# Optimization experiments

Measured on AMD Instinct MI355X. Metric: run time of the kernel, lower is better.

The kernel has to match this reference:

```python
"""Two-layer hybrid streaming encoder step (interleaved short-conv / multi-head latent attention).

Layer i uses token mixer (i mod 2): even layers = gated short convolution (LFM2 style),
odd layers = multi-head latent attention (DeepSeek-V3 style). Each branch carries a
Mamba-style SiLU gate path from its input projection; there is no separate channel mixer.
Pre-RMSNorm before every sub-layer, plain residual adds, one final RMSNorm.
All mixing is chunk-causal with CHUNK = 64 (the conv is strictly causal).

Inputs:
  x_prompt     (BATCH, SEQ, D_MODEL)          first SEQ frames of BATCH new streams (positions 0..SEQ-1)
  x_sample     (DEC_BATCH, DEC_SEQ, D_MODEL)  next frames of running streams (positions PAST_LEN..)
  state_conv   (N_CONV_LAYERS, DEC_BATCH, CONV_WIDTH-1, D_MODEL)  last conv-input rows
  cache_ckv    (N_MLA_LAYERS, DEC_BATCH, PAST_LEN, KV_LORA_RANK)  normalised KV latents
  cache_krope  (N_MLA_LAYERS, DEC_BATCH, PAST_LEN, QK_ROPE_DIM)   rotated decoupled rope keys
  + weights.
Outputs (tuple):
  y_prompt            (BATCH, SEQ, D_MODEL)
  y_sample            (DEC_BATCH, DEC_SEQ, D_MODEL)
  new_conv_prompt     (N_CONV_LAYERS, BATCH, CONV_WIDTH-1, D_MODEL)
  new_ckv_prompt      (N_MLA_LAYERS, BATCH, SEQ, KV_LORA_RANK)
  new_krope_prompt    (N_MLA_LAYERS, BATCH, SEQ, QK_ROPE_DIM)
  new_conv_sample     (N_CONV_LAYERS, DEC_BATCH, CONV_WIDTH-1, D_MODEL)
  new_ckv_sample      (N_MLA_LAYERS, DEC_BATCH, DEC_SEQ, KV_LORA_RANK)
  new_krope_sample    (N_MLA_LAYERS, DEC_BATCH, DEC_SEQ, QK_ROPE_DIM)
"""
import jax, jax.numpy as jnp
from jax import lax

D_MODEL = 1024
BATCH = 4
SEQ = 8192
DEPTH = 2
DEC_BATCH = 8
DEC_SEQ = 64
PAST_LEN = 4096

CHUNK = 64
N_MIXERS = 2
N_CONV_LAYERS = (DEPTH + 1) // 2
N_MLA_LAYERS = DEPTH // 2
CONV_WIDTH = 3
CONV_DIM = D_MODEL
N_HEADS = 16
QK_NOPE_DIM = 64
QK_ROPE_DIM = 32
V_HEAD_DIM = 64
QK_DIM = QK_NOPE_DIM + QK_ROPE_DIM
Q_LORA_RANK = 256
KV_LORA_RANK = 128
MLA_GATE_DIM = N_HEADS * V_HEAD_DIM
MLA_IN_DIM = Q_LORA_RANK + KV_LORA_RANK + QK_ROPE_DIM + MLA_GATE_DIM
ROPE_THETA = 10000.0
Q_BLOCK = 128
EPS = 1e-6
SM_SCALE = QK_DIM ** -0.5
NEG_INF = -1e30


def rms_norm(x, g):
    xf = x.astype(jnp.float32)
    y = xf * lax.rsqrt(jnp.mean(xf * xf, axis=-1, keepdims=True) + EPS)
    return (y * g.astype(jnp.float32)).astype(x.dtype)


def rope_cos_sin(pos):
    inv = 1.0 / (ROPE_THETA ** (jnp.arange(0, QK_ROPE_DIM, 2, dtype=jnp.float32) / QK_ROPE_DIM))
    ang = pos.astype(jnp.float32)[:, None] * inv[None, :]
    return jnp.cos(ang), jnp.sin(ang)


def apply_rope(x, cos, sin):
    xf = x.astype(jnp.float32)
    x1, x2 = xf[..., :QK_ROPE_DIM // 2], xf[..., QK_ROPE_DIM // 2:]
    out = jnp.concatenate([x1 * cos - x2 * sin, x2 * cos + x1 * sin], axis=-1)
    return out.astype(x.dtype)


def short_conv_mixer(h, conv_prev, w_in, conv_w, w_out):
    T = h.shape[1]
    b_gate, c_gate, xv, z = jnp.split(h @ w_in, 4, axis=-1)
    u = c_gate * xv
    up = jnp.concatenate([conv_prev.astype(u.dtype), u], axis=1)
    conv = up[:, 0:T] * conv_w[0]
    for k in range(1, CONV_WIDTH):
        conv = conv + up[:, k:k + T] * conv_w[k]
    y = (jax.nn.silu(z) * b_gate * conv) @ w_out
    return y, up[:, -(CONV_WIDTH - 1):]


def mla_project(h, pos, w_in, q_norm_g, w_qb, kv_norm_g):
    B, T, _ = h.shape
    p = h @ w_in
    q_lat = p[..., :Q_LORA_RANK]
    kv_lat = p[..., Q_LORA_RANK:Q_LORA_RANK + KV_LORA_RANK]
    k_rope = p[..., Q_LORA_RANK + KV_LORA_RANK:Q_LORA_RANK + KV_LORA_RANK + QK_ROPE_DIM]
    z = p[..., Q_LORA_RANK + KV_LORA_RANK + QK_ROPE_DIM:]
    q = (rms_norm(q_lat, q_norm_g) @ w_qb).reshape(B, T, N_HEADS, QK_DIM)
    cos, sin = rope_cos_sin(pos)
    q_rope = apply_rope(q[..., QK_NOPE_DIM:], cos[:, None, :], sin[:, None, :])
    q = jnp.concatenate([q[..., :QK_NOPE_DIM], q_rope], axis=-1)
    k_rope = apply_rope(k_rope, cos, sin)
    c_kv = rms_norm(kv_lat, kv_norm_g)
    return q, c_kv, k_rope, z


def mla_expand_kv(c_kv, k_rope, w_kvb):
    B, S, _ = c_kv.shape
    kv = (c_kv @ w_kvb).reshape(B, S, N_HEADS, QK_NOPE_DIM + V_HEAD_DIM)
    k_pe = jnp.broadcast_to(k_rope[:, :, None, :].astype(kv.dtype), (B, S, N_HEADS, QK_ROPE_DIM))
    k = jnp.concatenate([kv[..., :QK_NOPE_DIM], k_pe], axis=-1)
    v = kv[..., QK_NOPE_DIM:]
    return k, v


def attend(q, k, v, mask):
    s = jnp.einsum('bqhd,bkhd->bhqk', q, k).astype(jnp.float32) * SM_SCALE
    if mask is not None:
        s = jnp.where(mask[None, None], s, NEG_INF)
    p = jax.nn.softmax(s, axis=-1).astype(v.dtype)
    return jnp.einsum('bhqk,bkhd->bqhd', p, v)


def mla_prompt_attention(q, k, v):
    B, S = q.shape[0], q.shape[1]
    k_chunk = jnp.arange(S) // CHUNK

    def block(i):
        start = i * Q_BLOCK
        qb = lax.dynamic_slice_in_dim(q, start, Q_BLOCK, axis=1)
        q_chunk = (start + jnp.arange(Q_BLOCK)) // CHUNK
        mask = k_chunk[None, :] <= q_chunk[:, None]
        return attend(qb, k, v, mask)

    o = lax.map(block, jnp.arange(S // Q_BLOCK))
    return jnp.moveaxis(o, 0, 1).reshape(B, S, N_HEADS * V_HEAD_DIM)


def setup_inputs(seed: int = 0) -> dict:
    key = jax.random.key(seed)
    ks = jax.random.split(key, 20)
    f32 = jnp.float32

    def nrm(k, shape, scale):
        return jax.random.normal(k, shape, f32) * scale

    return {
        "x_prompt": nrm(ks[0], (BATCH, SEQ, D_MODEL), 1.0),
        "x_sample": nrm(ks[1], (DEC_BATCH, DEC_SEQ, D_MODEL), 1.0),
        "state_conv": nrm(ks[2], (N_CONV_LAYERS, DEC_BATCH, CONV_WIDTH - 1, CONV_DIM), 1.0),
        "cache_ckv": nrm(ks[3], (N_MLA_LAYERS, DEC_BATCH, PAST_LEN, KV_LORA_RANK), 1.0),
        "cache_krope": nrm(ks[4], (N_MLA_LAYERS, DEC_BATCH, PAST_LEN, QK_ROPE_DIM), 1.0),
        "norm_g": 1.0 + nrm(ks[5], (DEPTH, D_MODEL), 0.05),
        "final_norm_g": 1.0 + nrm(ks[6], (D_MODEL,), 0.05),
        "conv_w_in": nrm(ks[7], (N_CONV_LAYERS, D_MODEL, 4 * CONV_DIM), D_MODEL ** -0.5),
        "conv_w": nrm(ks[8], (N_CONV_LAYERS, CONV_WIDTH, CONV_DIM), CONV_WIDTH ** -0.5),
        "conv_w_out": nrm(ks[9], (N_CONV_LAYERS, CONV_DIM, D_MODEL), CONV_DIM ** -0.5),
        "mla_w_in": nrm(ks[10], (N_MLA_LAYERS, D_MODEL, MLA_IN_DIM), D_MODEL ** -0.5),
        "mla_q_norm_g": 1.0 + nrm(ks[11], (N_MLA_LAYERS, Q_LORA_RANK), 0.05),
        "mla_w_qb": nrm(ks[12], (N_MLA_LAYERS, Q_LORA_RANK, N_HEADS * QK_DIM), Q_LORA_RANK ** -0.5),
        "mla_kv_norm_g": 1.0 + nrm(ks[13], (N_MLA_LAYERS, KV_LORA_RANK), 0.05),
        "mla_w_kvb": nrm(ks[14], (N_MLA_LAYERS, KV_LORA_RANK, N_HEADS * (QK_NOPE_DIM + V_HEAD_DIM)), KV_LORA_RANK ** -0.5),
        "mla_w_out": nrm(ks[15], (N_MLA_LAYERS, MLA_GATE_DIM, D_MODEL), MLA_GATE_DIM ** -0.5),
    }


def reference(x_prompt, x_sample, state_conv, cache_ckv, cache_krope, norm_g, final_norm_g,
              conv_w_in, conv_w, conv_w_out, mla_w_in, mla_q_norm_g, mla_w_qb,
              mla_kv_norm_g, mla_w_kvb, mla_w_out):
    xp, xs = x_prompt, x_sample
    Bp, S, _ = xp.shape
    Bs, T, _ = xs.shape
    pos_p = jnp.arange(S, dtype=jnp.int32)
    pos_s = PAST_LEN + jnp.arange(T, dtype=jnp.int32)
    conv_p_states, conv_s_states = [], []
    ckv_p_rows, krope_p_rows, ckv_s_rows, krope_s_rows = [], [], [], []

    for i in range(DEPTH):
        j = i // N_MIXERS
        hp = rms_norm(xp, norm_g[i])
        hs = rms_norm(xs, norm_g[i])
        if i % N_MIXERS == 0:
            zeros_prev = jnp.zeros((Bp, CONV_WIDTH - 1, CONV_DIM), xp.dtype)
            yp, st_p = short_conv_mixer(hp, zeros_prev, conv_w_in[j], conv_w[j], conv_w_out[j])
            ys, st_s = short_conv_mixer(hs, state_conv[j], conv_w_in[j], conv_w[j], conv_w_out[j])
            conv_p_states.append(st_p)
            conv_s_states.append(st_s)
        else:
            qp, ckv_p, kr_p, zp = mla_project(hp, pos_p, mla_w_in[j], mla_q_norm_g[j], mla_w_qb[j], mla_kv_norm_g[j])
            kp, vp = mla_expand_kv(ckv_p, kr_p, mla_w_kvb[j])
            op = mla_prompt_attention(qp, kp, vp)
            yp = (jax.nn.silu(zp) * op) @ mla_w_out[j]

            qs, ckv_s, kr_s, zs = mla_project(hs, pos_s, mla_w_in[j], mla_q_norm_g[j], mla_w_qb[j], mla_kv_norm_g[j])
            ckv_all = jnp.concatenate([cache_ckv[j].astype(ckv_s.dtype), ckv_s], axis=1)
            kr_all = jnp.concatenate([cache_krope[j].astype(kr_s.dtype), kr_s], axis=1)
            ks_, vs_ = mla_expand_kv(ckv_all, kr_all, mla_w_kvb[j])
            os_ = attend(qs, ks_, vs_, None).reshape(Bs, T, N_HEADS * V_HEAD_DIM)
            ys = (jax.nn.silu(zs) * os_) @ mla_w_out[j]

            ckv_p_rows.append(ckv_p)
            krope_p_rows.append(kr_p)
            ckv_s_rows.append(ckv_s)
            krope_s_rows.append(kr_s)
        xp = xp + yp
        xs = xs + ys

    y_prompt = rms_norm(xp, final_norm_g)
    y_sample = rms_norm(xs, final_norm_g)
    new_conv_prompt = jnp.stack(conv_p_states, axis=0)
    new_ckv_prompt = jnp.stack(ckv_p_rows, axis=0)
    new_krope_prompt = jnp.stack(krope_p_rows, axis=0)
    new_conv_sample = jnp.stack(conv_s_states, axis=0)
    new_ckv_sample = jnp.stack(ckv_s_rows, axis=0)
    new_krope_sample = jnp.stack(krope_s_rows, axis=0)
    return (y_prompt, y_sample, new_conv_prompt, new_ckv_prompt, new_krope_prompt, new_conv_sample, new_ckv_sample, new_krope_sample)
```

## Files before the change

### kernel.hip

```cpp
#include <hip/hip_runtime.h>
#include <hip/hip_bf16.h>
#include <cstdio>
#include <cstdint>
#include <cmath>

#ifndef MK_N_LAUNCHES
#define MK_N_LAUNCHES 1
#endif

constexpr int DM = 1024, SEQ = 8192, NB = 4, MP = NB * SEQ, SB = 8, ST = 64, MS = SB * ST, MT = MP + MS;
constexpr int PAST = 4096, SKV = PAST + ST, SKVP = 4224;
constexpr int NH = 16, DN = 64, DR = 32, DQK = 96, DV = 64, QL = 256, KVL = 128;
constexpr int MKV = MP + SB * PAST + MS;
constexpr int NCHUNK = MT / 64;
constexpr float EPS = 1e-6f;
constexpr float LOG2E = 1.4426950408889634f;
constexpr float C2 = 0.10206207261596577f * 1.4426950408889634f;
constexpr size_t O_YP = 0, O_YS = (size_t)MP * DM, O_CONVP = O_YS + (size_t)MS * DM, O_CKVP = O_CONVP + NB * 2 * DM, O_KRP = O_CKVP + (size_t)MP * KVL,
                 O_CONVS = O_KRP + (size_t)MP * DR, O_CKVS = O_CONVS + SB * 2 * DM, O_KRS = O_CKVS + (size_t)MS * KVL, O_END = O_KRS + (size_t)MS * DR;
static_assert(O_END == 39428096, "output size");

constexpr size_t MiB = 1u << 20;
constexpr size_t al256(size_t x) { return (x + 255) & ~(size_t)255; }
constexpr size_t WS_CTL = 0, CTL_ZERO_BYTES = 1 * MiB;
// ... 124 lines not shown
    static constexpr bool PERM = false, AFTER_DRAIN = false;
    const bf16_t* xin; bf16_t* xo; float* ssq; const float* rinv;
    __device__ __forceinline__ void operator()(const f32x4 (&acc)[2][2][4][2], const Unit& u, int wr, int wc, int fr, int fq, int only = -1) const {
        asm volatile("" : "+v"(fr), "+v"(fq));
        const unsigned col0 = (unsigned)(u.pn * BM + wc * 32 + 8 * fq), off0 = (unsigned)(u.pm * BM + wr * 64 + fr) * DM + col0;
#pragma unroll
        for (int ai = 0; ai < 2; ++ai) {
            u32x4 xi[4][2]; float riv[4];
#pragma unroll
            for (int m = 0; m < 4; ++m) { if (only >= 0 && only != ai * 4 + m) continue;
                riv[m] = rinv ? rinv[u.pm * BM + ai * HALF + wr * 64 + m * 16 + fr] : 1.f;
#pragma unroll
                for (int bj = 0; bj < 2; ++bj) xi[m][bj] = __builtin_nontemporal_load((const u32x4*)(xin + (off0 + (unsigned)((ai * HALF + m * 16) * DM + bj * HALF)))); }
#pragma unroll
            for (int m = 0; m < 4; ++m) { if (only >= 0 && only != ai * 4 + m) continue; const unsigned row = (unsigned)(u.pm * BM + ai * HALF + wr * 64 + m * 16 + fr), off = off0 + (unsigned)((ai * HALF + m * 16) * DM); float ss = 0.f; const float ri = riv[m];
#pragma unroll
                for (int bj = 0; bj < 2; ++bj) { const u32x4 x = xi[m][bj]; f32x4 a = acc[ai][bj][m][0], b = acc[ai][bj][m][1];
                    a[0] = fmaf(__uint_as_float(x.x << 16), ri, a[0]); a[1] = fmaf(__uint_as_float(x.x & 0xffff0000u), ri, a[1]); a[2] = fmaf(__uint_as_float(x.y << 16), ri, a[2]); a[3] = fmaf(__uint_as_float(x.y & 0xffff0000u), ri, a[3]);
                    b[0] = fmaf(__uint_as_float(x.z << 16), ri, b[0]); b[1] = fmaf(__uint_as_float(x.z & 0xffff0000u), ri, b[1]); b[2] = fmaf(__uint_as_float(x.w << 16), ri, b[2]); b[3] = fmaf(__uint_as_float(x.w & 0xffff0000u), ri, b[3]);
                    ss += dot4(a) + dot4(b); *(u32x4*)(xo + (off + bj * HALF)) = pack8(a, b); }
                ss += __shfl_xor(ss, 16); ss += __shfl_xor(ss, 32);
                if (fq == 0) ssq[row * 16u + u.pn * 4 + wc] = ss; }
        }
    }
};

struct EpiResidNorm {
    static constexpr bool PERM = false, AFTER_DRAIN = false;
    const bf16_t* xin; float* y; const float* gf; float* xs; PG8_LAS float* sc;
    __device__ __forceinline__ void operator()(f32x4 (&acc)[2][2][4][2], const Unit& u, int wr, int wc, int fr, int fq, int only = -1) const {
        asm volatile("" : "+v"(fr), "+v"(fq));
        const unsigned col0 = (unsigned)(u.pn * BM + wc * 32 + 8 * fq);
#pragma unroll
        for (int ai = 0; ai < 2; ++ai)
#pragma unroll
            for (int m = 0; m < 4; ++m) { if (only >= 0 && only != ai * 4 + m) continue; const int rl = ai * HALF + wr * 64 + m * 16 + fr; const unsigned off = (unsigned)(u.pm * BM + rl) * DM + col0; float ss = 0.f;
#pragma unroll
                for (int bj = 0; bj < 2; ++bj) { const u32x4 xi = __builtin_nontemporal_load((const u32x4*)(xin + (off + bj * HALF))); f32x4 a = acc[ai][bj][m][0], b = acc[ai][bj][m][1];
                    a[0] += __uint_as_float(xi.x << 16); a[1] += __uint_as_float(xi.x & 0xffff0000u); a[2] += __uint_as_float(xi.y << 16); a[3] += __uint_as_float(xi.y & 0xffff0000u);
                    b[0] += __uint_as_float(xi.z << 16); b[1] += __uint_as_float(xi.z & 0xffff0000u); b[2] += __uint_as_float(xi.w << 16); b[3] += __uint_as_float(xi.w & 0xffff0000u);
                    ss += dot4(a) + dot4(b); acc[ai][bj][m][0] = a; acc[ai][bj][m][1] = b; }
                ss += __shfl_xor(ss, 16); ss += __shfl_xor(ss, 32);
                if (fq == 0) sc[rl * 4 + wc] = ss; }
        const int t = (wr * 4 + wc) * 64 + fq * 16 + fr;
        asm volatile("s_waitcnt lgkmcnt(0)" ::: "memory"); __builtin_amdgcn_s_barrier();
        if (t < 256 && (only < 0 || only == ((t >> 7) * 4 + ((t >> 4) & 3)))) { const f32x4 q4 = *(const PG8_LAS f32x4*)(sc + t * 4);   const float mine = (q4[0] + q4[1]) + (q4[2] + q4[3]);
            float* sl = xs + ((unsigned)(u.pm * 4) * 256u + t);
            __hip_atomic_store(sl + u.pn * 256, mine, __ATOMIC_RELAXED, __HIP_MEMORY_SCOPE_AGENT);
            float v[4]; unsigned sp = 0; bool ok;
            do { ok = true;
#pragma unroll
                for (int q = 0; q < 4; ++q) v[q] = __hip_atomic_load(sl + q * 256, __ATOMIC_RELAXED, __HIP_MEMORY_SCOPE_AGENT);
#pragma unroll
                for (int q = 0; q < 4; ++q) ok = ok && (q == u.pn || __float_as_uint(v[q]) != 0xFFFFFFFFu);
            } while (!ok && ++sp < (1u << 20));
#pragma unroll
            for (int q = 0; q < 4; ++q) v[q] = (q == u.pn) ? mine : v[q];
            sc[1024 + t] = 1.0f / sqrtf(((v[0] + v[1]) + (v[2] + v[3])) * (1.0f / DM) + EPS); }
        asm volatile("s_waitcnt lgkmcnt(0)" ::: "memory"); __builtin_amdgcn_s_barrier();
#pragma unroll
        for (int ai = 0; ai < 2; ++ai)
#pragma unroll
            for (int m = 0; m < 4; ++m) { if (only >= 0 && only != ai * 4 + m) continue; const int rl = ai * HALF + wr * 64 + m * 16 + fr; const float rs = sc[1024 + rl]; float* yr = y + ((unsigned)(u.pm * BM + rl) * DM + col0);
#pragma unroll
                for (int bj = 0; bj < 2; ++bj) { const f32x4 g0 = *(const f32x4*)(gf + col0 + bj * HALF), g1 = *(const f32x4*)(gf + col0 + bj * HALF + 4);
                    *(f32x4*)(yr + bj * HALF) = acc[ai][bj][m][0] * rs * g0; *(f32x4*)(yr + bj * HALF + 4) = acc[ai][bj][m][1] * rs * g1; } }
        asm volatile("s_waitcnt lgkmcnt(0)" ::: "memory"); __builtin_amdgcn_s_barrier();
    }
};

struct EpiMlaIn {
    static constexpr bool PERM = false, AFTER_DRAIN = false;
    const float* ssq1; const float* gkv; const float* rope; bf16_t* qlat; bf16_t* ckva; bf16_t* krp; bf16_t* krs; bf16_t* sz; float* out; float* ssqkv; PG8_LAS float* sc;
    __device__ __forceinline__ void operator()(const f32x4 (&acc)[2][2][4][2], const Unit& u, int wr, int wc, int fr, int fq, int only = -1) const {
        asm volatile("" : "+v"(fr), "+v"(fq));
        float rsv[2][4];
// ... 286 lines not shown
        cur = nxt; cA = nA; cB = nB; ++ui;
        if constexpr (ALIGN_EPI) { if (wr == 1) PG8_BAR; }
    }
    PG8_WAIT_V(0);
    if constexpr (!ALIGN_EPI) { if (wr == 0) PG8_BAR; }
    PG8_BAR;
    if constexpr (Epi::AFTER_DRAIN) { E.fused(acc, cur, wr, wc, fr, fq, lds, wid, lane); S.done(cur); }
#undef PG8_SA
#undef PG8_SB
#undef PG8_STAGE
#undef PG8_LDA
#undef PG8_LDB
#undef PG8_MMA
#undef PG8_WAIT_V
#undef PG8_WAIT_L
#undef PG8_BAR
#undef PG8_SCHED
}
}
namespace att {
using bf16x8 = __attribute__((ext_vector_type(8))) short;
using s16x4  = __attribute__((ext_vector_type(4))) short;
using f32x16 = __attribute__((ext_vector_type(16))) float;
using f32x4  = __attribute__((ext_vector_type(4))) float;
using u32x4  = __attribute__((ext_vector_type(4))) unsigned;
using u32x2  = __attribute__((ext_vector_type(2))) unsigned;
typedef unsigned short bf16_t;
constexpr int NW = 8, QBLK = 32, KVBLK = 64;
constexpr int KSLOT = 12288, VSLOT = 8192, OSTP = 68, NSLOT = 4;
constexpr int L_K = 0, L_V = NSLOT * KSLOT, L_WS = L_V + NSLOT * VSLOT, L_OST = L_WS + NW * 256, L_END = L_OST + NW * 32 * OSTP * 4;
constexpr float THR = 8.f;
#define SBAR() __builtin_amdgcn_sched_barrier(0)
__device__ __forceinline__ int crow(int r, int hi) { return (r & 3) + 8 * (r >> 2) + 4 * hi; }
__device__ __forceinline__ void glds16(const void* gbase, unsigned voff, unsigned lds_dst) { unsigned keep;
  asm volatile("s_mov_b32 %0, m0\n\ts_mov_b32 m0, %3\n\ts_nop 0\n\tglobal_load_lds_dwordx4 %1, %2\n\ts_mov_b32 m0, %0" : "=&s"(keep) : "v"(voff), "s"(gbase), "s"(lds_dst) : "memory"); }
#define WAIT_BAR(N) asm volatile("s_waitcnt vmcnt(" #N ") lgkmcnt(0)\n\ts_barrier" ::: "memory")
typedef float f32x2_t __attribute__((ext_vector_type(2))); typedef __bf16 bf16x2_t __attribute__((ext_vector_type(2)));
__device__ __forceinline__ unsigned cvtpk(float lo, float hi) { f32x2_t v = {lo, hi}; bf16x2_t b = __builtin_convertvector(v, bf16x2_t); return __builtin_bit_cast(unsigned, b); }

template <bool FIRST>
__device__ __forceinline__ bool rowmax_dec(f32x16& p0, f32x16& p1, float& mhat, f32x16& negm, float& alpha) {
  float pmax = p0[0];
#pragma unroll
  for (int r = 1; r < 16; ++r) pmax = fmaxf(pmax, p0[r]);
#pragma unroll
  for (int r = 0; r < 16; ++r) pmax = fmaxf(pmax, p1[r]);
  { auto rr = __builtin_amdgcn_permlane32_swap(__float_as_uint(pmax), __float_as_uint(pmax), false, false);
    pmax = fmaxf(__uint_as_float(rr[0]), __uint_as_float(rr[1])); }
  alpha = 1.f;
  if (FIRST || __builtin_expect(__any(pmax > THR), 0)) {
    const float dl = FIRST ? pmax : fmaxf(pmax, 0.f); mhat += dl;
#pragma unroll
    for (int r = 0; r < 16; ++r) { p0[r] -= dl; p1[r] -= dl; }
#pragma unroll
    for (int r = 0; r < 16; ++r) negm[r] = -mhat;
    alpha = __builtin_amdgcn_exp2f(-dl);
    return true;
  }
  return false;
}
__device__ __forceinline__ void finishSM(f32x16& p0, f32x16& p1, float alpha, float& l_reg, bf16x8& pa0, bf16x8& pa1, bf16x8& pa2, bf16x8& pa3) {
#pragma unroll
  for (int r = 0; r < 16; ++r) p0[r] = __builtin_amdgcn_exp2f(p0[r]);
#pragma unroll
  for (int r = 0; r < 16; ++r) p1[r] = __builtin_amdgcn_exp2f(p1[r]);
  float ps = 0;
#pragma unroll
  for (int r = 0; r < 16; ++r) ps += p0[r];
// ... 35 lines not shown
  od = __builtin_amdgcn_mfma_f32_32x32x16_bf16(pa3, PK(l3, h3), od, 0, 0, 0);
#undef PK
}
struct VFrag8 { s16x4 l0, h0, l1, h1, l2, h2, l3, h3; };
__device__ __forceinline__ void pv_read0(VFrag8& f, int vb) {
  f.l0 = tr_read<v_rd_off(0, 0, 0)>(vb); f.h0 = tr_read<v_rd_off(0, 0, 1)>(vb); f.l1 = tr_read<v_rd_off(0, 1, 0)>(vb); f.h1 = tr_read<v_rd_off(0, 1, 1)>(vb);
  f.l2 = tr_read<v_rd_off(0, 2, 0)>(vb); f.h2 = tr_read<v_rd_off(0, 2, 1)>(vb); f.l3 = tr_read<v_rd_off(0, 3, 0)>(vb); f.h3 = tr_read<v_rd_off(0, 3, 1)>(vb);
}
__device__ __forceinline__ void pv_mma0(f32x16& od, const VFrag8& f, bf16x8 pa0, bf16x8 pa1, bf16x8 pa2, bf16x8 pa3) {
  asm volatile("s_waitcnt lgkmcnt(0)" ::: "memory"); SBAR();
#define PK(L, H) (bf16x8){L[0], L[1], L[2], L[3], H[0], H[1], H[2], H[3]}
  od = __builtin_amdgcn_mfma_f32_32x32x16_bf16(pa0, PK(f.l0, f.h0), od, 0, 0, 0);
  od = __builtin_amdgcn_mfma_f32_32x32x16_bf16(pa1, PK(f.l1, f.h1), od, 0, 0, 0);
  od = __builtin_amdgcn_mfma_f32_32x32x16_bf16(pa2, PK(f.l2, f.h2), od, 0, 0, 0);
  od = __builtin_amdgcn_mfma_f32_32x32x16_bf16(pa3, PK(f.l3, f.h3), od, 0, 0, 0);
#undef PK
}
__device__ __forceinline__ void pv_all(f32x16* o, int vb, bf16x8 pa0, bf16x8 pa1, bf16x8 pa2, bf16x8 pa3) {
  pv_one<0>(o[0], vb, pa0, pa1, pa2, pa3); pv_one<1>(o[1], vb, pa0, pa1, pa2, pa3);
}

__device__ __forceinline__ void attn_unit(const bool SAMPLE, const bool DRY, const bool PRE, const bf16_t* __restrict__ Qb, const bf16_t* __restrict__ Kh, const bf16_t* __restrict__ Vh, const bf16_t* __restrict__ KRh,
                                          const bf16_t* KhN, const bf16_t* VhN, const bf16_t* KRhN, const bf16_t* QbN, const bool SAMPLE_N, bf16_t* G, int NT, int visb, char* lds) {
  int tid_ = threadIdx.x; asm volatile("" : "+v"(tid_));
  const int tid = tid_, wid = __builtin_amdgcn_readfirstlane(tid >> 6), lane = tid & 63, r32 = lane & 31, hi = lane >> 5;
  char* V_lds = lds + L_V; char* K_lds = lds + L_K;
  float* ws = (float*)(lds + L_WS) + wid * 64; float* li_l = ws; float* al_l = ws + 32;
  float* ost = (float*)(lds + L_OST) + wid * 32 * OSTP;
  const unsigned lds0 = (unsigned)(uintptr_t)lds;
  const int wq = SAMPLE ? (wid & 1) : wid, vis = SAMPLE ? visb : visb + (wid >> 1);
  const unsigned lo = (unsigned)(wid * 1024 + lane * 16), lor = (unsigned)(wid * 512 + (lane & 31) * 16);
  const unsigned kdst = lds0 + L_K + wid * 1024, rdst = lds0 + L_K + 8 * 1024 + wid * 512, vdst = lds0 + L_V + wid * 1024;
#define DMA_K(t, slot) do { const unsigned t_ = (unsigned)(t); glds16((const char*)Kh + (size_t)t_ * 8192u, lo, (unsigned)__builtin_amdgcn_readfirstlane(kdst + (slot))); \
    if (lane < 32) glds16((const char*)KRh + (size_t)t_ * 4096u, lor, (unsigned)__builtin_amdgcn_readfirstlane(rdst + (slot))); } while (0)
#define DMA_V(t, slot) glds16((const char*)Vh + (size_t)(unsigned)(t) * 8192u, lo, (unsigned)__builtin_amdgcn_readfirstlane(vdst + (slot) / 3 * 2))
#define SLOTK(t) ((((unsigned)(t)) & (NSLOT - 1)) * KSLOT)
#define ISSUE_PAIR(j_, FULL) do { if ((FULL) || (j_) + 2 < NT) DMA_K((j_) + 2, SLOTK((j_) + 2)); if ((FULL) || (j_) + 3 < NT) DMA_K((j_) + 3, SLOTK((j_) + 3)); \
    if ((FULL) || (j_) + 1 < NT) DMA_V((j_) + 1, SLOTK((j_) + 1)); if ((FULL) || (j_) + 2 < NT) DMA_V((j_) + 2, SLOTK((j_) + 2)); } while (0)
  if (!PRE) { DMA_K(0, 0); DMA_V(0, 0); DMA_K(1, KSLOT); DMA_K(2, 2 * KSLOT); }
  if (SAMPLE && wid >= 2) {
    asm volatile("s_waitcnt vmcnt(0)" ::: "memory"); WAIT_BAR(0);
    DMA_V(1, SLOTK(1)); WAIT_BAR(0);
    for (int j = 1; j + 1 < NT; j += 2) { ISSUE_PAIR(j, false); WAIT_BAR(0); }
    WAIT_BAR(0);
    if (KhN) { const unsigned t0_ = 0u; (void)t0_;
      glds16((const char*)KhN, lo, (unsigned)__builtin_amdgcn_readfirstlane(kdst)); if (lane < 32) glds16((const char*)KRhN, lor, (unsigned)__builtin_amdgcn_readfirstlane(rdst));
      glds16((const char*)VhN, lo, (unsigned)__builtin_amdgcn_readfirstlane(vdst));
      glds16((const char*)KhN + 8192, lo, (unsigned)__builtin_amdgcn_readfirstlane(kdst + KSLOT)); if (lane < 32) glds16((const char*)KRhN + 4096, lor, (unsigned)__builtin_amdgcn_readfirstlane(rdst + KSLOT));
      glds16((const char*)KhN + 16384, lo, (unsigned)__builtin_amdgcn_readfirstlane(kdst + 2 * KSLOT)); if (lane < 32) glds16((const char*)KRhN + 8192, lor, (unsigned)__builtin_amdgcn_readfirstlane(rdst + 2 * KSLOT)); }
    asm volatile("s_waitcnt lgkmcnt(0)\n\ts_barrier" ::: "memory");
    return;
  }
  float mhat = 0.f, l_reg = 0; f32x16 o[2] = {}; f32x16 negm = {}; bf16x8 kf[12], qr[6];
  { const unsigned qof = (unsigned)((wq * QBLK + r32) * DQK + hi * 8);
#pragma unroll
    for (int d0 = 0; d0 < 6; ++d0) qr[d0] = *reinterpret_cast<const bf16x8*>(Qb + (qof + d0 * 16)); }
  const int vb0 = (int)(uintptr_t)V_lds + v_rd_base(lane);
#define RESC(a) do { if (hi == 0) al_l[r32] = (a); asm volatile("s_waitcnt lgkmcnt(0)" ::: "memory"); \
    _Pragma("unroll") for (int d = 0; d < 2; ++d) _Pragma("unroll") for (int r = 0; r < 16; ++r) o[d][r] *= al_l[crow(r, hi)]; } while (0)
#define MASK(P0, P1, t) do { if ((t) > vis) { _Pragma("unroll") for (int r = 0; r < 16; ++r) { P0[r] = -INFINITY; P1[r] = -INFINITY; } } } while (0)
  f32x16 pA0, pA1, pB0, pB1; float alA, alB; bf16x8 pa0, pa1, pa2, pa3;
#define VOFF(s) ((s) / 3 * 2)
  asm volatile("s_waitcnt vmcnt(0)" ::: "memory");
  WAIT_BAR(0);
  kload<0, 6>(kf, K_lds, r32, hi);
  qkt(pA0, pA1, kf, qr, negm); rowmax_dec<true>(pA0, pA1, mhat, negm, alA); alA = 0.f;
  DMA_V(1, SLOTK(1));
  WAIT_BAR(0);
#define QK_SGB() do { __builtin_amdgcn_sched_group_barrier(0x100, 12, 0); __builtin_amdgcn_sched_group_barrier(0x400, 4, 0); __builtin_amdgcn_sched_group_barrier(0x002, 4, 0); _Pragma("unroll") for (int i_ = 0; i_ < 12; ++i_) { __builtin_amdgcn_sched_group_barrier(0x008, 1, 0); \
      __builtin_amdgcn_sched_group_barrier(0x400, 3, 0); __builtin_amdgcn_sched_group_barrier(0x002, 5, 0); } } while (0)
#define STEP(C0, C1, P0, P1, alC, alP, t, MSK, DMA_) do { \
    const bool vc_ = !(MSK) || (t) <= vis, vp_ = !(MSK) || (t) - 1 <= vis; \
    SBAR(); if (vc_) { kload<0, 6>(kf, K_lds + SLOTK(t), r32, hi); qkt(C0, C1, kf, qr, negm); } \
    if (vp_) finishSM(P0, P1, alP, l_reg, pa0, pa1, pa2, pa3); if (!(MSK)) QK_SGB(); SBAR(); \
    VFrag8 vf_; if (vp_) pv_read0(vf_, vb0 + VOFF(SLOTK((t) - 1))); SBAR(); \
    DMA_; SBAR(); \
    if (vp_) { pv_mma0(o[0], vf_, pa0, pa1, pa2, pa3); pv_one<1>(o[1], vb0 + VOFF(SLOTK((t) - 1)), pa0, pa1, pa2, pa3); } \
    if (vc_) { if (rowmax_dec<false>(C0, C1, mhat, negm, alC)) RESC(alC); } else alC = 1.f; } while (0)
  int j = 1; const int jm = visb < NT - 4 ? visb : NT - 4;
  for (; j + 1 <= jm; j += 2) { STEP(pB0, pB1, pA0, pA1, alB, alA, j, false, ISSUE_PAIR(j, true)); STEP(pA0, pA1, pB0, pB1, alA, alB, j + 1, false, (void)0); WAIT_BAR(0); }
  for (; j + 1 < NT; j += 2) { STEP(pB0, pB1, pA0, pA1, alB, alA, j, true, ISSUE_PAIR(j, false)); STEP(pA0, pA1, pB0, pB1, alA, alB, j + 1, true, (void)0); WAIT_BAR(0); }
  STEP(pB0, pB1, pA0, pA1, alB, alA, NT - 1, true, (void)0); WAIT_BAR(0);
  const unsigned sl_prev = SLOTK(NT - 1);
  if (KhN) {
#define DMA_KN(t, slot) do { const unsigned t_ = (unsigned)(t); glds16((const char*)KhN + (size_t)t_ * 8192u, lo, (unsigned)__builtin_amdgcn_readfirstlane(kdst + (slot))); \
    if (lane < 32) glds16((const char*)KRhN + (size_t)t_ * 4096u, lor, (unsigned)__builtin_amdgcn_readfirstlane(rdst + (slot))); } while (0)
    DMA_KN(0, 0); glds16((const char*)VhN, lo, (unsigned)__builtin_amdgcn_readfirstlane(vdst)); DMA_KN(1, KSLOT); DMA_KN(2, 2 * KSLOT);
#undef DMA_KN
  }
  u32x4 zz[4];
  if ((!SAMPLE || wid < 2) && !DRY) {
#pragma unroll
    for (int i = 0; i < 4; ++i) zz[i] = __builtin_nontemporal_load((const u32x4*)(G + (unsigned)((wq * QBLK + i * 8 + (lane >> 3)) * DM + (lane & 7) * 8))); }
  if (NT - 1 <= vis) { finishSM(pB0, pB1, alB, l_reg, pa0, pa1, pa2, pa3); SBAR();
    pv_all(o, vb0 + VOFF(sl_prev), pa0, pa1, pa2, pa3); }
  if (hi == 0) li_l[r32] = l_reg; asm volatile("s_waitcnt lgkmcnt(0)" ::: "memory");
#pragma unroll
  for (int r = 0; r < 16; ++r) { const int orow = crow(r, hi); const float rl = __builtin_amdgcn_rcpf(li_l[orow]);
    ost[orow * OSTP + r32] = o[0][r] * rl; ost[orow * OSTP + 32 + r32] = o[1][r] * rl; }
  asm volatile("s_waitcnt lgkmcnt(0)" ::: "memory");
  if ((!SAMPLE || wid < 2) && !DRY) {
#pragma unroll
    for (int i = 0; i < 4; ++i) { const int row = i * 8 + (lane >> 3), ch = lane & 7;
      const f32x4 a = *(const f32x4*)(ost + row * OSTP + ch * 8), b = *(const f32x4*)(ost + row * OSTP + ch * 8 + 4);
      bf16_t* gp = G + (unsigned)((wq * QBLK + row) * DM + ch * 8); const u32x4 z_ = zz[i]; u32x4 w;
      w.x = cvtpk(a[0] * __uint_as_float(z_.x << 16), a[1] * __uint_as_float(z_.x & 0xffff0000u));
      w.y = cvtpk(a[2] * __uint_as_float(z_.y << 16), a[3] * __uint_as_float(z_.y & 0xffff0000u));
      w.z = cvtpk(b[0] * __uint_as_float(z_.z << 16), b[1] * __uint_as_float(z_.z & 0xffff0000u));
      w.w = cvtpk(b[2] * __uint_as_float(z_.w << 16), b[3] * __uint_as_float(z_.w & 0xffff0000u));
      *(u32x4*)gp = w; }
  }
  asm volatile("s_waitcnt lgkmcnt(0)\n\ts_barrier" ::: "memory");
#undef DMA_K
#undef DMA_V
#undef RESC
#undef MASK
#undef ROT
#undef VOFF
#undef SLOTK
// ... 232 lines not shown
        v = (f32x4){__uint_as_float(x1.z << 16), __uint_as_float(x1.z & 0xffff0000u), __uint_as_float(x1.w << 16), __uint_as_float(x1.w & 0xffff0000u)}; *(f32x4*)(yr + 516) = v * rs * gv[3];
    }
}
__device__ __forceinline__ void p6_attention(Frame& F, const Args& a, char* lds, const bool dry) {
    unsigned char* ws = a.ws;
    const bf16* Qp = (const bf16*)a.out; const bf16* Qs = Qp + QP_ELEMS; const bf16* Kp = (const bf16*)(ws + WS_K); const bf16* Ks = Kp + KP_ELEMS;
    const bf16* Vp = (const bf16*)(ws + WS_V); const bf16* Vs = Vp + KP_ELEMS; const bf16* krp = (const bf16*)(ws + WS_KRP); const bf16* krs = (const bf16*)(ws + WS_KRS);
    bf16* sz = (bf16*)(ws + WS_B);
    int nun, typeA = 0, grp = 0, s = 0; unsigned long long tab = 0;
    if (F.G == 256) { grp = F.vcu >> 3; const int j = F.vcu & 7; s = j & 3; typeA = j < 4; nun = typeA ? 9 : 8;
        tab = j == 0 ? 0x00720d41561eull : j == 1 ? 0x827a2dc35e3eull : j == 2 ? 0x08528c45465cull : j == 3 ? 0x8a5aacc74e7cull : j == 4 ? 0x04624f49769full : j == 5 ? 0x866a6fcb7ebfull : j == 6 ? 0x0c42ce4d66ddull : 0x8e4aeecf6efdull; }
    else nun = (64 * 32 + 128 - F.vcu + F.G - 1) / F.G;
#define UDESC(i, smp, idx, qb) do { \
        if (F.G == 256) { smp = typeA && (i) == 8; const unsigned e_ = (unsigned)(tab >> (6 * ((i) & 7))) & 63u; qb = (int)(e_ & 31u); idx = smp ? grp * 4 + s : 2 * grp + (int)(e_ >> 5); \
        } else { const int u_ = F.vcu + (i) * F.G; smp = u_ >= 2048; idx = smp ? u_ - 2048 : (u_ >> 5); qb = 31 - (u_ & 31); } } while (0)
#define UPTRS(smp, idx, K_, V_, R_) do { const int b__ = (idx) >> 4; K_ = smp ? Ks + (size_t)(idx) * SKVP * DN : Kp + (size_t)(idx) * SEQ * DN; V_ = smp ? Vs + (size_t)(idx) * SKVP * DV : Vp + (size_t)(idx) * SEQ * DV; \
        R_ = smp ? krs + (size_t)b__ * SKVP * DR : krp + (size_t)b__ * SEQ * DR; } while (0)
    for (int i = 0; i < nun; ++i) {
        bool smp; int idx, qb = 0; UDESC(i, smp, idx, qb);
        const int b_ = idx >> 4, h_ = idx & 15;
        const bf16* Qb = smp ? Qs + (size_t)idx * ST * DQK : Qp + ((size_t)idx * SEQ + 256 * qb) * DQK;
        const bf16 *Kh, *Vh, *KRh, *KhN = nullptr, *VhN = nullptr, *KRhN = nullptr, *QbN = nullptr; bool smpn = false; UPTRS(smp, idx, Kh, Vh, KRh);
        if (i + 1 < nun) { int idxn, qbn = 0; UDESC(i + 1, smpn, idxn, qbn); UPTRS(smpn, idxn, KhN, VhN, KRhN); QbN = smpn ? Qs + (size_t)idxn * ST * DQK : Qp + ((size_t)idxn * SEQ + 256 * qbn) * DQK; }
        bf16* Gp = sz + (smp ? ((size_t)MP + b_ * ST) * DM : ((size_t)b_ * SEQ + 256 * qb) * DM) + h_ * 64;
        att::attn_unit(smp, dry, i > 0, Qb, Kh, Vh, KRh, KhN, VhN, KRhN, QbN, smpn, Gp, smp ? 66 : 4 * qb + 4, smp ? 64 : 4 * qb, lds);
    }
#undef UDESC
#undef UPTRS
}

constexpr int PER_PHASE = 9;
constexpr int N_LAUNCHES = MK_N_LAUNCHES;
static_assert(N_LAUNCHES == 1 || N_LAUNCHES == PER_PHASE, "MK_N_LAUNCHES is 1 or 9");
constexpr int CW_BAR = 4096, CW_SPLIT = 8192;
#ifndef PROBE_DUP
#define PROBE_DUP 0
#endif
#define DUP(k) (((PROBE_DUP) >> (k)) & 1)

__global__ void __launch_bounds__(NWAVES * 64, 2) mk_fwd(Args args) {
    extern __shared__ __attribute__((aligned(16))) unsigned char lds[];
    Frame F;
    F.lds = (LAS unsigned char*)lds;
    F.MISC = (volatile LAS unsigned*)(F.lds + MISC_OFF);
    F.tid = threadIdx.x; F.lane = F.tid & 63; F.wave = __builtin_amdgcn_readfirstlane(F.tid >> 6);
    F.G = gridDim.x; { const int bx = blockIdx.x; F.vcu = (F.G % 8 == 0) ? (bx % 8) * (F.G / 8) + bx / 8 : bx; }
    unsigned char* ws = args.ws;
    F.ctl = (gu32*)(ws + WS_CTL);
    for (int u = F.tid; u < (LDS_BYTES - LDSCTL_OFF) / 4; u += NWAVES * 64) ((LAS unsigned*)(F.lds + LDSCTL_OFF))[u] = 0u;
    __syncthreads();
    XcdBarrier bar; bar.bar = (unsigned*)(F.ctl + CW_BAR); bar.x = 0; bar.st = nullptr;
    if (N_LAUNCHES == 1) bar = xcd_barrier_post((unsigned*)(F.ctl + CW_BAR), F.MISC + 8);
#define GRID_BAR() do { if (N_LAUNCHES == 1) xcd_barrier(bar); } while (0)
#define KV_CACHED(U0, N) do { pg8::Gemm g{(const pg8::bf16_t*)(ws + WS_CKVA), (const pg8::bf16_t*)(ws + WS_W5T), MKV, 2048, 128}; pg8::CachedOrder S{(U0), (N)}; \
        pg8::EpiKV E{(const float*)(ws + WS_SSQKV), (pg8::bf16_t*)(ws + WS_K), (pg8::bf16_t*)(ws + WS_V), args.out, 0}; \
        pg8::gemm_phase<pg8::EpiKV, pg8::CachedOrder, true, true>(F.lds + RING_OFF, g, S, E); } while (0)
    const bool tails = (F.G == 256);
    const bool split = tails && N_LAUNCHES == 1;
#define SPLIT_TAIL(EPI, E_, A_, B_, N_, PM_, PN_, TU_, SL_, SCR_, K_) do { \
        pg8::Gemm gs{(const pg8::bf16_t*)(A_) + (SL_) * 128, (const pg8::bf16_t*)(B_) + (SL_) * 128, MT, (N_), 1024, 2}; pg8::OneUnit O1{(PM_), (PN_), 1}; \
        pg8::EpiSplit<EPI> ES{E_, (float*)(SCR_), (unsigned*)(F.ctl + CW_SPLIT + 256 * (K_)), (TU_), (SL_)}; \
        pg8::gemm_phase<pg8::EpiSplit<EPI>, pg8::OneUnit, true, true>(F.lds + RING_OFF, gs, O1, ES); } while (0)
    const int lo = args.ph_lo, hi = args.ph_hi;
#define IN(k) (lo <= (k) && (k) < hi)
#define BOTH(k) (IN(k) && IN((k) + 1))
    const int bx = (int)blockIdx.x;
// ... 51 lines not shown
    const bool fuse78 = tails && N_LAUNCHES == 1 && IN(7) && IN(8);
    if (fuse78) {
        pg8::Gemm g{(const pg8::bf16_t*)(ws + WS_B), (const pg8::bf16_t*)(ws + WS_W6T), MT, 1024, 1024}; pg8::PanelOrder S{bx, split ? 128 : 130};
        pg8::EpiResidNorm E{(const pg8::bf16_t*)(ws + WS_A), args.out, args.in[6], (float*)(ws + WS_SSQ2), (PG8_LAS float*)(F.lds + RING_OFF + pg8::STAGE_BYTES)};
        pg8::gemm_phase<pg8::EpiResidNorm, pg8::PanelOrder, true, true>(F.lds + RING_OFF, g, S, E);
        if (split && bx < 64) SPLIT_TAIL(pg8::EpiResidNorm, E, ws + WS_B, ws + WS_W6T, 1024, 128 + (bx >> 5), (bx >> 3) & 3, bx >> 3, bx & 7, ws + WS_K, 2);
    }
    if (IN(7) && !fuse78) for (int rep = 0; rep <= DUP(7); ++rep) {
        pg8::Gemm g{(const pg8::bf16_t*)(ws + WS_B), (const pg8::bf16_t*)(ws + WS_W6T), MT, 1024, 1024}; pg8::StaticOrder S; S.init(MT, 1024, F.G, bx);
        pg8::EpiResid E{(const pg8::bf16_t*)(ws + WS_A), (pg8::bf16_t*)(ws + WS_K), (float*)(ws + WS_SSQ2), nullptr};
        pg8::gemm_phase<pg8::EpiResid, pg8::StaticOrder, true, true>(F.lds + RING_OFF, g, S, E);
        if (BOTH(7)) GRID_BAR();
    }
    if (IN(8) && !fuse78) { p8_final(F, args); }
#undef IN
#undef BOTH
#undef GRID_BAR
}

extern "C" void kernel_launch(void* const* d_in, const int* in_sizes, int n_in, void* d_out, int out_size, void* d_ws, size_t ws_size, hipStream_t stream) {
    static int grid = 0;
    if (grid == 0) {
        if (n_in != 16 || in_sizes[0] != MP * DM || in_sizes[1] != MS * DM || (size_t)out_size != O_END || ws_size < WS_END) {
            fprintf(stderr, "kernel_launch: shape mismatch: n_in %d in0 %d in1 %d out %d ws %zu (need >= %zu)\n", n_in, n_in > 0 ? in_sizes[0] : -1, n_in > 1 ? in_sizes[1] : -1, out_size, ws_size, (size_t)WS_END); grid = -1; return; }
        int dev = 0, cus = 0, per_cu = 0;
        if (hipGetDevice(&dev) != hipSuccess || hipDeviceGetAttribute(&cus, hipDeviceAttributeMultiprocessorCount, dev) != hipSuccess) { fprintf(stderr, "kernel_launch: device query failed\n"); grid = -1; return; }
        if (hipFuncSetAttribute((const void*)mk_fwd, hipFuncAttributeMaxDynamicSharedMemorySize, LDS_BYTES) != hipSuccess) { fprintf(stderr, "kernel_launch: hipFuncSetAttribute failed\n"); grid = -1; return; }
        if (hipOccupancyMaxActiveBlocksPerMultiprocessor(&per_cu, (const void*)mk_fwd, NWAVES * 64, LDS_BYTES) != hipSuccess || per_cu < 1) { fprintf(stderr, "kernel_launch: occupancy query says %d blocks per CU\n", per_cu); per_cu = 1; }
        (void)hipGetLastError();
        grid = cus;
        fprintf(stderr, "kernel_launch: grid %d (occupancy %d per CU)\n", grid, per_cu);
    }
    if (grid < 0) return;
    if (hipMemsetAsync((char*)d_ws + WS_CTL, 0, CTL_ZERO_BYTES, stream) != hipSuccess) { fprintf(stderr, "kernel_launch: memset failed\n"); return; }
    Args a{};
    for (int i = 0; i < 16; ++i) a.in[i] = (const float*)d_in[i];
    a.out = (float*)d_out; a.ws = (unsigned char*)d_ws;
    if (N_LAUNCHES == 1) {
        a.ph_lo = 0; a.ph_hi = PER_PHASE; a.li = 0;
        void* kargs[] = {&a};
        const hipError_t le = hipLaunchCooperativeKernel((const void*)mk_fwd, dim3(grid), dim3(NWAVES * 64), kargs, LDS_BYTES, stream);
        if (le != hipSuccess) fprintf(stderr, "kernel_launch: cooperative launch failed: %s (grid %d)\n", hipGetErrorName(le), grid);
    } else {
        for (int li = 0; li < PER_PHASE; ++li) {
            a.ph_lo = li; a.ph_hi = li + 1; a.li = li;
            hipLaunchKernelGGL(mk_fwd, dim3(grid), dim3(NWAVES * 64), LDS_BYTES, stream, a);
            const hipError_t le = hipPeekAtLastError();
            if (le != hipSuccess) { fprintf(stderr, "kernel_launch: launch %d failed: %s\n", li, hipGetErrorName(le)); break; }
        }
    }
}
```

Measured before the change: 1.433 ms.

## Batch residual loads, unroll attention loop by four, trim per-call memset

```diff
diff --git a/kernel.hip b/kernel.hip
--- a/kernel.hip
+++ b/kernel.hip
@@ -180,16 +180,22 @@
         asm volatile("" : "+v"(fr), "+v"(fq));
         const unsigned col0 = (unsigned)(u.pn * BM + wc * 32 + 8 * fq);
 #pragma unroll
-        for (int ai = 0; ai < 2; ++ai)
-#pragma unroll
-            for (int m = 0; m < 4; ++m) { if (only >= 0 && only != ai * 4 + m) continue; const int rl = ai * HALF + wr * 64 + m * 16 + fr; const unsigned off = (unsigned)(u.pm * BM + rl) * DM + col0; float ss = 0.f;
-#pragma unroll
-                for (int bj = 0; bj < 2; ++bj) { const u32x4 xi = __builtin_nontemporal_load((const u32x4*)(xin + (off + bj * HALF))); f32x4 a = acc[ai][bj][m][0], b = acc[ai][bj][m][1];
+        for (int ai = 0; ai < 2; ++ai) {
+            u32x4 xv[4][2];
+#pragma unroll
+            for (int m = 0; m < 4; ++m) { if (only >= 0 && only != ai * 4 + m) continue; const unsigned off = (unsigned)(u.pm * BM + ai * HALF + wr * 64 + m * 16 + fr) * DM + col0;
+#pragma unroll
+                for (int bj = 0; bj < 2; ++bj) xv[m][bj] = __builtin_nontemporal_load((const u32x4*)(xin + (off + bj * HALF))); }
+#pragma unroll
+            for (int m = 0; m < 4; ++m) { if (only >= 0 && only != ai * 4 + m) continue; const int rl = ai * HALF + wr * 64 + m * 16 + fr; float ss = 0.f;
+#pragma unroll
+                for (int bj = 0; bj < 2; ++bj) { const u32x4 xi = xv[m][bj]; f32x4 a = acc[ai][bj][m][0], b = acc[ai][bj][m][1];
                     a[0] += __uint_as_float(xi.x << 16); a[1] += __uint_as_float(xi.x & 0xffff0000u); a[2] += __uint_as_float(xi.y << 16); a[3] += __uint_as_float(xi.y & 0xffff0000u);
                     b[0] += __uint_as_float(xi.z << 16); b[1] += __uint_as_float(xi.z & 0xffff0000u); b[2] += __uint_as_float(xi.w << 16); b[3] += __uint_as_float(xi.w & 0xffff0000u);
                     ss += dot4(a) + dot4(b); acc[ai][bj][m][0] = a; acc[ai][bj][m][1] = b; }
                 ss += __shfl_xor(ss, 16); ss += __shfl_xor(ss, 32);
                 if (fq == 0) sc[rl * 4 + wc] = ss; }
+        }
         const int t = (wr * 4 + wc) * 64 + fq * 16 + fr;
         asm volatile("s_waitcnt lgkmcnt(0)" ::: "memory"); __builtin_amdgcn_s_barrier();
         if (t < 256 && (only < 0 || only == ((t >> 7) * 4 + ((t >> 4) & 3)))) { const f32x4 q4 = *(const PG8_LAS f32x4*)(sc + t * 4);   const float mine = (q4[0] + q4[1]) + (q4[2] + q4[3]);
@@ -542,8 +548,10 @@
 constexpr float THR = 8.f;
 #define SBAR() __builtin_amdgcn_sched_barrier(0)
 __device__ __forceinline__ int crow(int r, int hi) { return (r & 3) + 8 * (r >> 2) + 4 * hi; }
-__device__ __forceinline__ void glds16(const void* gbase, unsigned voff, unsigned lds_dst) { unsigned keep;
-  asm volatile("s_mov_b32 %0, m0\n\ts_mov_b32 m0, %3\n\ts_nop 0\n\tglobal_load_lds_dwordx4 %1, %2\n\ts_mov_b32 m0, %0" : "=&s"(keep) : "v"(voff), "s"(gbase), "s"(lds_dst) : "memory"); }
+__device__ __forceinline__ void glds16(const void* gbase, unsigned voff, unsigned lds_dst) {
+  asm volatile("s_mov_b32 m0, %2\n\ts_nop 0\n\tglobal_load_lds_dwordx4 %0, %1" :: "v"(voff), "s"(gbase), "s"(lds_dst) : "memory", "m0"); }
+__device__ __forceinline__ void glds16_lo32(const void* gbase, unsigned voff, unsigned lds_dst) {
+  asm volatile("s_mov_b32 m0, %2\n\ts_mov_b32 exec_hi, 0\n\tglobal_load_lds_dwordx4 %0, %1\n\ts_mov_b32 exec_hi, -1" :: "v"(voff), "s"(gbase), "s"(lds_dst) : "memory", "m0"); }
 #define WAIT_BAR(N) asm volatile("s_waitcnt vmcnt(" #N ") lgkmcnt(0)\n\ts_barrier" ::: "memory")
 typedef float f32x2_t __attribute__((ext_vector_type(2))); typedef __bf16 bf16x2_t __attribute__((ext_vector_type(2)));
 __device__ __forceinline__ unsigned cvtpk(float lo, float hi) { f32x2_t v = {lo, hi}; bf16x2_t b = __builtin_convertvector(v, bf16x2_t); return __builtin_bit_cast(unsigned, b); }
@@ -645,22 +653,22 @@
   const unsigned lo = (unsigned)(wid * 1024 + lane * 16), lor = (unsigned)(wid * 512 + (lane & 31) * 16);
   const unsigned kdst = lds0 + L_K + wid * 1024, rdst = lds0 + L_K + 8 * 1024 + wid * 512, vdst = lds0 + L_V + wid * 1024;
 #define DMA_K(t, slot) do { const unsigned t_ = (unsigned)(t); glds16((const char*)Kh + (size_t)t_ * 8192u, lo, (unsigned)__builtin_amdgcn_readfirstlane(kdst + (slot))); \
-    if (lane < 32) glds16((const char*)KRh + (size_t)t_ * 4096u, lor, (unsigned)__builtin_amdgcn_readfirstlane(rdst + (slot))); } while (0)
+    glds16_lo32((const char*)KRh + (size_t)t_ * 4096u, lor, (unsigned)__builtin_amdgcn_readfirstlane(rdst + (slot))); } while (0)
 #define DMA_V(t, slot) glds16((const char*)Vh + (size_t)(unsigned)(t) * 8192u, lo, (unsigned)__builtin_amdgcn_readfirstlane(vdst + (slot) / 3 * 2))
 #define SLOTK(t) ((((unsigned)(t)) & (NSLOT - 1)) * KSLOT)
-#define ISSUE_PAIR(j_, FULL) do { if ((FULL) || (j_) + 2 < NT) DMA_K((j_) + 2, SLOTK((j_) + 2)); if ((FULL) || (j_) + 3 < NT) DMA_K((j_) + 3, SLOTK((j_) + 3)); \
-    if ((FULL) || (j_) + 1 < NT) DMA_V((j_) + 1, SLOTK((j_) + 1)); if ((FULL) || (j_) + 2 < NT) DMA_V((j_) + 2, SLOTK((j_) + 2)); } while (0)
+#define ISSUE_PAIR(j_, jc_, FULL) do { if ((FULL) || (j_) + 2 < NT) DMA_K((j_) + 2, SLOTK((jc_) + 2)); if ((FULL) || (j_) + 3 < NT) DMA_K((j_) + 3, SLOTK((jc_) + 3)); \
+    if ((FULL) || (j_) + 1 < NT) DMA_V((j_) + 1, SLOTK((jc_) + 1)); if ((FULL) || (j_) + 2 < NT) DMA_V((j_) + 2, SLOTK((jc_) + 2)); } while (0)
   if (!PRE) { DMA_K(0, 0); DMA_V(0, 0); DMA_K(1, KSLOT); DMA_K(2, 2 * KSLOT); }
   if (SAMPLE && wid >= 2) {
     asm volatile("s_waitcnt vmcnt(0)" ::: "memory"); WAIT_BAR(0);
     DMA_V(1, SLOTK(1)); WAIT_BAR(0);
-    for (int j = 1; j + 1 < NT; j += 2) { ISSUE_PAIR(j, false); WAIT_BAR(0); }
+    for (int j = 1; j + 1 < NT; j += 2) { ISSUE_PAIR(j, j, false); WAIT_BAR(0); }
     WAIT_BAR(0);
     if (KhN) { const unsigned t0_ = 0u; (void)t0_;
-      glds16((const char*)KhN, lo, (unsigned)__builtin_amdgcn_readfirstlane(kdst)); if (lane < 32) glds16((const char*)KRhN, lor, (unsigned)__builtin_amdgcn_readfirstlane(rdst));
+      glds16((const char*)KhN, lo, (unsigned)__builtin_amdgcn_readfirstlane(kdst)); glds16_lo32((const char*)KRhN, lor, (unsigned)__builtin_amdgcn_readfirstlane(rdst));
       glds16((const char*)VhN, lo, (unsigned)__builtin_amdgcn_readfirstlane(vdst));
-      glds16((const char*)KhN + 8192, lo, (unsigned)__builtin_amdgcn_readfirstlane(kdst + KSLOT)); if (lane < 32) glds16((const char*)KRhN + 4096, lor, (unsigned)__builtin_amdgcn_readfirstlane(rdst + KSLOT));
-      glds16((const char*)KhN + 16384, lo, (unsigned)__builtin_amdgcn_readfirstlane(kdst + 2 * KSLOT)); if (lane < 32) glds16((const char*)KRhN + 8192, lor, (unsigned)__builtin_amdgcn_readfirstlane(rdst + 2 * KSLOT)); }
+      glds16((const char*)KhN + 8192, lo, (unsigned)__builtin_amdgcn_readfirstlane(kdst + KSLOT)); glds16_lo32((const char*)KRhN + 4096, lor, (unsigned)__builtin_amdgcn_readfirstlane(rdst + KSLOT));
+      glds16((const char*)KhN + 16384, lo, (unsigned)__builtin_amdgcn_readfirstlane(kdst + 2 * KSLOT)); glds16_lo32((const char*)KRhN + 8192, lor, (unsigned)__builtin_amdgcn_readfirstlane(rdst + 2 * KSLOT)); }
     asm volatile("s_waitcnt lgkmcnt(0)\n\ts_barrier" ::: "memory");
     return;
   }
@@ -680,24 +688,27 @@
   qkt(pA0, pA1, kf, qr, negm); rowmax_dec<true>(pA0, pA1, mhat, negm, alA); alA = 0.f;
   DMA_V(1, SLOTK(1));
   WAIT_BAR(0);
-#define QK_SGB() do { __builtin_amdgcn_sched_group_barrier(0x100, 12, 0); __builtin_amdgcn_sched_group_barrier(0x400, 4, 0); __builtin_amdgcn_sched_group_barrier(0x002, 4, 0); _Pragma("unroll") for (int i_ = 0; i_ < 12; ++i_) { __builtin_amdgcn_sched_group_barrier(0x008, 1, 0); \
-      __builtin_amdgcn_sched_group_barrier(0x400, 3, 0); __builtin_amdgcn_sched_group_barrier(0x002, 5, 0); } } while (0)
-#define STEP(C0, C1, P0, P1, alC, alP, t, MSK, DMA_) do { \
+#define QK_SGB() do { __builtin_amdgcn_sched_group_barrier(0x100, 12, 0); __builtin_amdgcn_sched_group_barrier(0x400, 10, 0); __builtin_amdgcn_sched_group_barrier(0x002, 10, 0); _Pragma("unroll") for (int i_ = 0; i_ < 12; ++i_) { __builtin_amdgcn_sched_group_barrier(0x008, 1, 0); \
+      __builtin_amdgcn_sched_group_barrier(0x400, 2, 0); __builtin_amdgcn_sched_group_barrier(0x002, 4, 0); } } while (0)
+#define STEP(C0, C1, P0, P1, alC, alP, t, tc, MSK, DMA_) do { \
     const bool vc_ = !(MSK) || (t) <= vis, vp_ = !(MSK) || (t) - 1 <= vis; \
-    SBAR(); if (vc_) { kload<0, 6>(kf, K_lds + SLOTK(t), r32, hi); qkt(C0, C1, kf, qr, negm); } \
+    SBAR(); if (vc_) { kload<0, 6>(kf, K_lds + SLOTK(tc), r32, hi); qkt(C0, C1, kf, qr, negm); } \
     if (vp_) finishSM(P0, P1, alP, l_reg, pa0, pa1, pa2, pa3); if (!(MSK)) QK_SGB(); SBAR(); \
-    VFrag8 vf_; if (vp_) pv_read0(vf_, vb0 + VOFF(SLOTK((t) - 1))); SBAR(); \
+    VFrag8 vf_; if (vp_) pv_read0(vf_, vb0 + VOFF(SLOTK((tc) - 1))); SBAR(); \
     DMA_; SBAR(); \
-    if (vp_) { pv_mma0(o[0], vf_, pa0, pa1, pa2, pa3); pv_one<1>(o[1], vb0 + VOFF(SLOTK((t) - 1)), pa0, pa1, pa2, pa3); } \
-    if (vc_) { if (rowmax_dec<false>(C0, C1, mhat, negm, alC)) RESC(alC); } else alC = 1.f; } while (0)
+    if (vp_) { pv_mma0(o[0], vf_, pa0, pa1, pa2, pa3); pv_one<1>(o[1], vb0 + VOFF(SLOTK((tc) - 1)), pa0, pa1, pa2, pa3); } \
+    if (vc_) { if (__builtin_expect(rowmax_dec<false>(C0, C1, mhat, negm, alC), 0)) RESC(alC); } else alC = 1.f; } while (0)
   int j = 1; const int jm = visb < NT - 4 ? visb : NT - 4;
-  for (; j + 1 <= jm; j += 2) { STEP(pB0, pB1, pA0, pA1, alB, alA, j, false, ISSUE_PAIR(j, true)); STEP(pA0, pA1, pB0, pB1, alA, alB, j + 1, false, (void)0); WAIT_BAR(0); }
-  for (; j + 1 < NT; j += 2) { STEP(pB0, pB1, pA0, pA1, alB, alA, j, true, ISSUE_PAIR(j, false)); STEP(pA0, pA1, pB0, pB1, alA, alB, j + 1, true, (void)0); WAIT_BAR(0); }
-  STEP(pB0, pB1, pA0, pA1, alB, alA, NT - 1, true, (void)0); WAIT_BAR(0);
+  for (; j + 3 <= jm; j += 4) {
+    STEP(pB0, pB1, pA0, pA1, alB, alA, j, 1, false, ISSUE_PAIR(j, 1, true)); STEP(pA0, pA1, pB0, pB1, alA, alB, j + 1, 2, false, (void)0); WAIT_BAR(0);
+    STEP(pB0, pB1, pA0, pA1, alB, alA, j + 2, 3, false, ISSUE_PAIR(j + 2, 3, true)); STEP(pA0, pA1, pB0, pB1, alA, alB, j + 3, 4, false, (void)0); WAIT_BAR(0); }
+  for (; j + 1 <= jm; j += 2) { STEP(pB0, pB1, pA0, pA1, alB, alA, j, j, false, ISSUE_PAIR(j, j, true)); STEP(pA0, pA1, pB0, pB1, alA, alB, j + 1, j + 1, false, (void)0); WAIT_BAR(0); }
+  for (; j + 1 < NT; j += 2) { STEP(pB0, pB1, pA0, pA1, alB, alA, j, j, true, ISSUE_PAIR(j, j, false)); STEP(pA0, pA1, pB0, pB1, alA, alB, j + 1, j + 1, true, (void)0); WAIT_BAR(0); }
+  STEP(pB0, pB1, pA0, pA1, alB, alA, NT - 1, NT - 1, true, (void)0); WAIT_BAR(0);
   const unsigned sl_prev = SLOTK(NT - 1);
   if (KhN) {
 #define DMA_KN(t, slot) do { const unsigned t_ = (unsigned)(t); glds16((const char*)KhN + (size_t)t_ * 8192u, lo, (unsigned)__builtin_amdgcn_readfirstlane(kdst + (slot))); \
-    if (lane < 32) glds16((const char*)KRhN + (size_t)t_ * 4096u, lor, (unsigned)__builtin_amdgcn_readfirstlane(rdst + (slot))); } while (0)
+    glds16_lo32((const char*)KRhN + (size_t)t_ * 4096u, lor, (unsigned)__builtin_amdgcn_readfirstlane(rdst + (slot))); } while (0)
     DMA_KN(0, 0); glds16((const char*)VhN, lo, (unsigned)__builtin_amdgcn_readfirstlane(vdst)); DMA_KN(1, KSLOT); DMA_KN(2, 2 * KSLOT);
 #undef DMA_KN
   }
@@ -996,6 +1007,8 @@
 constexpr int PER_PHASE = 9;
 constexpr int N_LAUNCHES = MK_N_LAUNCHES;
 static_assert(N_LAUNCHES == 1 || N_LAUNCHES == PER_PHASE, "MK_N_LAUNCHES is 1 or 9");
+constexpr size_t CTL_USED_BYTES = 64 * 1024;
+static_assert((8192 + 256 * 3) * 4 <= 64 * 1024 && CTL_USED_BYTES <= CTL_ZERO_BYTES, "control words inside the per-call memset");
 constexpr int CW_BAR = 4096, CW_SPLIT = 8192;
 #ifndef PROBE_DUP
 #define PROBE_DUP 0
@@ -1113,7 +1126,7 @@
         fprintf(stderr, "kernel_launch: grid %d (occupancy %d per CU)\n", grid, per_cu);
     }
     if (grid < 0) return;
-    if (hipMemsetAsync((char*)d_ws + WS_CTL, 0, CTL_ZERO_BYTES, stream) != hipSuccess) { fprintf(stderr, "kernel_launch: memset failed\n"); return; }
+    if (hipMemsetAsync((char*)d_ws + WS_CTL, 0, CTL_USED_BYTES, stream) != hipSuccess) { fprintf(stderr, "kernel_launch: memset failed\n"); return; }
     Args a{};
     for (int i = 0; i < 16; ++i) a.in[i] = (const float*)d_in[i];
     a.out = (float*)d_out; a.ws = (unsigned char*)d_ws;
```

After: 1.419 ms, median of 2. About the same (-1.0%).
